# Optimization experiments

Hardware: AMD Instinct MI355X
Metric: run time of the kernel (lower is better)

## Reference

```python
import jax
import jax.numpy as jnp
from jax import lax
import numpy as np

D_MODEL = 4096
BATCH = 2
SEQ = 8192
DEPTH = 2

GRID_W = 64
CTX_LEN = 256
ROPE_THETA = 10000.0
Q_BLOCK = 128
EPS = 1e-6

GQA_HEADS = 16
GQA_KV_HEADS = 4
GQA_HEAD_DIM = 128
MLA_HEADS = 16
MLA_Q_LORA = 1024
MLA_KV_LORA = 512
MLA_NOPE = 128
MLA_ROPE = 64
MLA_V = 128
ATT_MIX = GQA_HEADS * GQA_HEAD_DIM + MLA_HEADS * MLA_V
ATT_SIZES = [GQA_HEADS * GQA_HEAD_DIM, GQA_KV_HEADS * GQA_HEAD_DIM, GQA_KV_HEADS * GQA_HEAD_DIM,
             MLA_Q_LORA, MLA_KV_LORA, MLA_ROPE]
ATT_IN = sum(ATT_SIZES) + ATT_MIX

GLA_HEADS = 6
GLA_DK = 256
GLA_DV = 512
GLA_GATE_RANK = 16
GLA_GATE_TAU = 16.0
GLA_CHUNK = 64
FNET_GROUPS = 4
FNET_DIM = 256
REC_MIX = GLA_HEADS * GLA_DV + FNET_GROUPS * FNET_DIM
REC_SIZES = [GLA_HEADS * GLA_DK, GLA_HEADS * GLA_DK, GLA_HEADS * GLA_DV,
             GLA_GATE_RANK, GLA_GATE_RANK, FNET_GROUPS * FNET_DIM]
REC_IN = sum(REC_SIZES) + REC_MIX

N_EVEN = (DEPTH + 1) // 2
N_ODD = DEPTH // 2


F32 = jnp.float32


def rms_norm(x, g):
    xf = x.astype(F32)
    y = xf * lax.rsqrt(jnp.mean(xf * xf, axis=-1, keepdims=True) + EPS)
    return (y * g.astype(F32)).astype(x.dtype)


def split_cols(p, sizes):
    return jnp.split(p, [int(s) for s in np.cumsum(sizes)], axis=-1)


def axial_rope(n, rot_dim):
    rows = n // GRID_W
    row = jnp.repeat(jnp.arange(rows, dtype=F32), GRID_W)
    col = jnp.tile(jnp.arange(GRID_W, dtype=F32), rows)
    quarter = rot_dim // 4
    inv_freq = ROPE_THETA ** (-jnp.arange(quarter, dtype=F32) / quarter)
    ang = jnp.concatenate([row[:, None] * inv_freq, col[:, None] * inv_freq], axis=-1)
    return jnp.cos(ang), jnp.sin(ang)


def apply_rope(x, rope):
    if rope is None:
        return x
    cos, sin = rope
    cos = cos[None, :, None, :]
    sin = sin[None, :, None, :]
    x1, x2 = jnp.split(x.astype(F32), 2, axis=-1)
    return jnp.concatenate([x1 * cos - x2 * sin, x1 * sin + x2 * cos], axis=-1).astype(x.dtype)


def block_attention(q, k, v, scale):
    b, sq, hkv, grp, dh = q.shape
    nb = sq // Q_BLOCK
    qb = q.reshape(b, nb, Q_BLOCK, hkv, grp, dh).transpose(1, 0, 2, 3, 4, 5)

    def one_block(qblk):
        s = jnp.einsum('bqhgd,bkhd->bhgqk', qblk, k, preferred_element_type=F32) * scale
        p = jax.nn.softmax(s, axis=-1).astype(v.dtype)
        return jnp.einsum('bhgqk,bkhd->bqhgd', p, v)

    o = lax.map(one_block, qb)
    return o.transpose(1, 0, 2, 3, 4, 5).reshape(b, sq, hkv * grp * v.shape[-1])


def attn_prep(h, w_in, qn_g, kn_g, cq_g, ckv_g, w_uq, w_ukv, rope_a, rope_b):
    b, s, _ = h.shape
    qa, ka, va, cq, ckv, kr, gate = split_cols(h @ w_in, ATT_SIZES)
    qa = apply_rope(rms_norm(qa.reshape(b, s, GQA_HEADS, GQA_HEAD_DIM), qn_g), rope_a)
    ka = apply_rope(rms_norm(ka.reshape(b, s, GQA_KV_HEADS, GQA_HEAD_DIM), kn_g), rope_a)
    va = va.reshape(b, s, GQA_KV_HEADS, GQA_HEAD_DIM)
    qb = (rms_norm(cq, cq_g) @ w_uq).reshape(b, s, MLA_HEADS, MLA_NOPE + MLA_ROPE)
    qb = jnp.concatenate([qb[..., :MLA_NOPE], apply_rope(qb[..., MLA_NOPE:], rope_b)], axis=-1)
    kv = (rms_norm(ckv, ckv_g) @ w_ukv).reshape(b, s, MLA_HEADS, MLA_NOPE + MLA_V)
    kr = apply_rope(kr.reshape(b, s, 1, MLA_ROPE), rope_b)
    kb = jnp.concatenate([kv[..., :MLA_NOPE], jnp.broadcast_to(kr, (b, s, MLA_HEADS, MLA_ROPE))], axis=-1)
    vb = kv[..., MLA_NOPE:]
    return qa, ka, va, qb, kb, vb, gate


def attn_mixer(h_lat, h_ctx, w_in, qn_g, kn_g, cq_g, ckv_g, w_uq, w_ukv, w_out, need_ctx):
    n = h_lat.shape[1]
    rope_a = axial_rope(n, GQA_HEAD_DIM)
    rope_b = axial_rope(n, MLA_ROPE)
    qa, ka, va, qb, kb, vb, g = attn_prep(h_lat, w_in, qn_g, kn_g, cq_g, ckv_g, w_uq, w_ukv, rope_a, rope_b)
    qa_c, ka_c, va_c, qb_c, kb_c, vb_c, g_c = attn_prep(h_ctx, w_in, qn_g, kn_g, cq_g, ckv_g, w_uq, w_ukv, None, None)
    group = GQA_HEADS // GQA_KV_HEADS

    def mix(qa, qb, ka, va, kb, vb, g):
        b, s = qa.shape[:2]
        oa = block_attention(qa.reshape(b, s, GQA_KV_HEADS, group, GQA_HEAD_DIM), ka, va, GQA_HEAD_DIM ** -0.5)
        ob = block_attention(qb.reshape(b, s, MLA_HEADS, 1, MLA_NOPE + MLA_ROPE), kb, vb,
                             (MLA_NOPE + MLA_ROPE) ** -0.5)
        y = jnp.concatenate([oa, ob], axis=-1) * jax.nn.silu(g)
        return y @ w_out

    out_lat = mix(qa, qb,
                  jnp.concatenate([ka, ka_c], axis=1), jnp.concatenate([va, va_c], axis=1),
                  jnp.concatenate([kb, kb_c], axis=1), jnp.concatenate([vb, vb_c], axis=1), g)
    out_ctx = mix(qa_c, qb_c, ka_c, va_c, kb_c, vb_c, g_c) if need_ctx else None
    return out_lat, out_ctx


def rec_prep(h, w_in, wg_f, bg_f, wg_b, bg_b):
    b, s, _ = h.shape
    q, k, v, gdf, gdb, u, gate = split_cols(h @ w_in, REC_SIZES)
    q = q.reshape(b, s, GLA_HEADS, GLA_DK) * (GLA_DK ** -0.5)
    k = k.reshape(b, s, GLA_HEADS, GLA_DK)
    v = v.reshape(b, s, GLA_HEADS, GLA_DV)

    def log_gate(gd, w, bias):
        z = (gd @ w + bias).astype(F32)
        return (jax.nn.log_sigmoid(z) / GLA_GATE_TAU).reshape(b, s, GLA_HEADS, GLA_DK)

    lf = log_gate(gdf, wg_f, bg_f)
    lb = log_gate(gdb, wg_b, bg_b)
    u = u.reshape(b, s, FNET_GROUPS, FNET_DIM)
    return q, k, v, lf, lb, u, gate


def gla_scan(q, k, v, lg, s0):
    b, s, h, dk = q.shape
    dv = v.shape[-1]
    nc = s // GLA_CHUNK

    def chunks(t):
        return t.reshape(b, nc, GLA_CHUNK, h, t.shape[-1]).transpose(1, 0, 3, 2, 4)

    mask = jnp.tril(jnp.ones((GLA_CHUNK, GLA_CHUNK), dtype=bool))

    def step(state, inp):
        qc, kc, vc, gc = inp
        qf = qc.astype(F32)
        kf = kc.astype(F32)
        vf = vc.astype(F32)
        cum = jnp.cumsum(gc, axis=2)
        o_inter = jnp.einsum('bhcd,bhde->bhce', qf * jnp.exp(cum), state)
        decay = jnp.exp(jnp.where(mask[:, :, None], cum[:, :, :, None, :] - cum[:, :, None, :, :], -jnp.inf))
        att = jnp.einsum('bhid,bhjd,bhijd->bhij', qf, kf, decay)
        o_intra = jnp.einsum('bhij,bhje->bhie', att, vf)
        last = cum[:, :, -1, :]
        state = jnp.exp(last)[..., None] * state + jnp.einsum(
            'bhcd,bhce->bhde', kf * jnp.exp(last[:, :, None, :] - cum), vf)
        return state, o_inter + o_intra

    state, o = lax.scan(step, s0, (chunks(q), chunks(k), chunks(v), chunks(lg)))
    o = o.transpose(1, 0, 3, 2, 4).reshape(b, s, h, dv).astype(v.dtype)
    return o, state


def gla_bidir(q, k, v, lf, lb, sf0, sb0):
    of, sf = gla_scan(q, k, v, lf, sf0)
    ob, sb = gla_scan(jnp.flip(q, 1), jnp.flip(k, 1), jnp.flip(v, 1), jnp.flip(lb, 1), sb0)
    return of + jnp.flip(ob, 1), sf, sb


def fourier_mix(u):
    return jnp.fft.fft2(u.astype(F32), axes=(1, 3), norm='ortho').real.astype(u.dtype)


def rec_mixer(h_lat, h_ctx, w_in, wg_f, bg_f, wg_b, bg_b, on_g, w_out, need_ctx):
    q, k, v, lf, lb, u, g = rec_prep(h_lat, w_in, wg_f, bg_f, wg_b, bg_b)
    qc, kc, vc, lfc, lbc, uc, gc = rec_prep(h_ctx, w_in, wg_f, bg_f, wg_b, bg_b)
    zero = jnp.zeros((h_ctx.shape[0], GLA_HEADS, GLA_DK, GLA_DV), F32)
    o_ctx, s_f, s_b = gla_bidir(qc, kc, vc, lfc, lbc, zero, zero)
    o_lat, _, _ = gla_bidir(q, k, v, lf, lb, s_f, s_b)

    def finish(o, u, g):
        b, s = o.shape[:2]
        o = rms_norm(o, on_g).reshape(b, s, GLA_HEADS * GLA_DV)
        f = fourier_mix(u).reshape(b, s, FNET_GROUPS * FNET_DIM)
        return (jnp.concatenate([o, f], axis=-1) * jax.nn.silu(g)) @ w_out

    out_lat = finish(o_lat, u, g)
    out_ctx = finish(o_ctx, uc, gc) if need_ctx else None
    return out_lat, out_ctx


def setup_inputs(seed: int = 0) -> dict:
    key = jax.random.key(seed)
    ks = iter(jax.random.split(key, 32))
    D = D_MODEL

    def nrm(shape, std):
        return jax.random.normal(next(ks), shape, jnp.float32) * std

    def gain(shape):
        return 1.0 + nrm(shape, 0.02)

    return {
        'x': nrm((BATCH, SEQ, D), 1.0),
        'c': nrm((BATCH, D), 1.0),
        'ctx': nrm((BATCH, CTX_LEN, D), 1.0),
        'c_ctx': nrm((D,), 1.0),
        'norm_g': gain((DEPTH, D)),
        'ada_w': nrm((DEPTH, D, 3 * D), 0.5 * D ** -0.5),
        'ada_b': nrm((DEPTH, 3 * D), 0.02),
        'att_w_in': nrm((N_EVEN, D, ATT_IN), D ** -0.5),
        'att_qn_g': gain((N_EVEN, GQA_HEAD_DIM)),
        'att_kn_g': gain((N_EVEN, GQA_HEAD_DIM)),
        'mla_cq_g': gain((N_EVEN, MLA_Q_LORA)),
        'mla_ckv_g': gain((N_EVEN, MLA_KV_LORA)),
        'mla_w_uq': nrm((N_EVEN, MLA_Q_LORA, MLA_HEADS * (MLA_NOPE + MLA_ROPE)), MLA_Q_LORA ** -0.5),
        'mla_w_ukv': nrm((N_EVEN, MLA_KV_LORA, MLA_HEADS * (MLA_NOPE + MLA_V)), MLA_KV_LORA ** -0.5),
        'att_w_out': nrm((N_EVEN, ATT_MIX, D), ATT_MIX ** -0.5),
        'rec_w_in': nrm((N_ODD, D, REC_IN), D ** -0.5),
        'gla_wg_f': nrm((N_ODD, GLA_GATE_RANK, GLA_HEADS * GLA_DK), GLA_GATE_RANK ** -0.5),
        'gla_bg_f': nrm((N_ODD, GLA_HEADS * GLA_DK), 0.1),
        'gla_wg_b': nrm((N_ODD, GLA_GATE_RANK, GLA_HEADS * GLA_DK), GLA_GATE_RANK ** -0.5),
        'gla_bg_b': nrm((N_ODD, GLA_HEADS * GLA_DK), 0.1),
        'gla_on_g': gain((N_ODD, GLA_DV)),
        'rec_w_out': nrm((N_ODD, REC_MIX, D), REC_MIX ** -0.5),
# ... rest of the reference not shown
```

## Files before the change

### kernel.hip

```cpp
#define MODE 4
#define ATT_PP 1
#define ATT_PP_PRIO 3
#define ATT_PP_PRIO_S 0
#include <hip/hip_runtime.h>
#include <cstdio>
#include <cstdint>
namespace fk {
#define LAS __attribute__((address_space(3)))
#define GAS __attribute__((address_space(1)))
typedef unsigned short bf16_t;
typedef short bf16x8 __attribute__((ext_vector_type(8)));
typedef short s16x4 __attribute__((ext_vector_type(4)));
typedef float f32x2 __attribute__((ext_vector_type(2)));
typedef float f32x4 __attribute__((ext_vector_type(4)));
typedef float f32x8 __attribute__((ext_vector_type(8)));
typedef float f32x16 __attribute__((ext_vector_type(16)));
typedef unsigned u32x2 __attribute__((ext_vector_type(2)));
typedef unsigned u32x4 __attribute__((ext_vector_type(4)));

constexpr int NWAVES = 8, NTHR = 512;
constexpr int D = 4096, NB = 2, S = 8192, CTX = 256, SB = S + CTX  , M = NB * SB  , NPANEL = M / 256  , PPB = SB / 256  ;
constexpr float EPS = 1e-6f;

__device__ __forceinline__ unsigned cvt_pk_bf16(float lo, float hi) { unsigned r; asm volatile("v_cvt_pk_bf16_f32 %0, %1, %2" : "=v"(r) : "v"(lo), "v"(hi)); return r; }
// ... 113 lines not shown
    unsigned voffA[2], voffB[2];
#pragma unroll
    for (int i = 0; i < 2; ++i) { int R, C; stage_rc(tid * 16 + i * 8192, R, C); const int Rb = Epi::PERM ? ((R & ~31) + perm32(R & 31)) : R;
        voffA[i] = (unsigned)(R * g.lda + C) * 2u; voffB[i] = (unsigned)(Rb * g.ldb + C) * 2u; }
    const size_t kstep = (size_t)(BK * 2);
    const size_t hstepA = (size_t)HALF * g.lda * 2, hstepB = (size_t)HALF * g.ldb * 2;
    const size_t tstepA = 2 * hstepA, tstepB = 2 * hstepB;
    const unsigned ldsw = (unsigned)wid * 1024u;
    const int aoff = lds_byte(wr * 64 + fr, fq * 8), boff = lds_byte(wc * 32 + fr, fq * 8);
#define PG8_SA(b, h) (((b) * 2 + (h)) * HTB)
#define PG8_SB(b, h) ((4 + (b) * 2 + (h)) * HTB)
#define PG8_STAGE(bufoff, gbase, voff) do { _Pragma("unroll") for (int _i = 0; _i < 2; ++_i) \
        __builtin_amdgcn_global_load_lds((const unsigned*)((const char*)(gbase) + (voff)[_i]), (LAS unsigned*)(lds + (bufoff) + ldsw + _i * 8192), 16, 0, 0); } while (0)
#define PG8_LDA(dst, b, h) do { _Pragma("unroll") for (int m = 0; m < 4; ++m) _Pragma("unroll") for (int k = 0; k < 2; ++k) dst[m][k] = *(const LAS bf16x8*)(lds + PG8_SA(b, h) + aoff + m * 2048 + k * 1024); } while (0)
#define PG8_LDB(dst, b, h) do { _Pragma("unroll") for (int n = 0; n < 2; ++n) _Pragma("unroll") for (int k = 0; k < 2; ++k) dst[n][k] = *(const LAS bf16x8*)(lds + PG8_SB(b, h) + boff + n * 2048 + k * 1024); } while (0)
#define PG8_MMA(ai, bj, At, Bt) do { __builtin_amdgcn_s_setprio(1); _Pragma("unroll") for (int m = 0; m < 4; ++m) _Pragma("unroll") for (int n = 0; n < 2; ++n) _Pragma("unroll") for (int k = 0; k < 2; ++k) \
        acc[ai][bj][m][n] = __builtin_amdgcn_mfma_f32_16x16x32_bf16(Bt[n][k], At[m][k], acc[ai][bj][m][n], 0, 0, 0); __builtin_amdgcn_s_setprio(0); } while (0)
#define PG8_WAIT_V(n) asm volatile("s_waitcnt vmcnt(" #n ")" ::: "memory")
#define PG8_WAIT_L(n) asm volatile("s_waitcnt lgkmcnt(" #n ")" ::: "memory")
#define PG8_BAR __builtin_amdgcn_s_barrier()
#define PG8_SCHED __builtin_amdgcn_sched_barrier(0)
    Unit cur, nxt; int ui = 0;
    if (!S.next(0, cur)) return;
    f32x4 acc[2][2][4][2];
#pragma unroll
    for (int a = 0; a < 2; ++a)
#pragma unroll
        for (int b = 0; b < 2; ++b)
#pragma unroll
            for (int m = 0; m < 4; ++m)
#pragma unroll
// ... 201 lines not shown
    LAS float* scr = (LAS float*)(F.lds + F.wave * 8448);
    const int gw = F.bid * NWAVES + F.wave - w0;
    for (int it = gw; it < 64 * 128; it += nw) { const int nb = it % 128, kb = it / 128; tr_item(a.in[21], 4096, 4096, (bf16_t*)(a.ws + WS_WO2), scr, kb * 64, nb * 32, F.lane, nb * 32 + (F.lane & 31), nullptr, 1.f); }
}
constexpr int FKP = 4224;
__device__ __forceinline__ void dm_gen(const Frame& F, bf16_t* dm, int w0, int nw) {
    for (int r = w0; r < 8192; r += nw) { const int half = r >> 12, k = r & 4095;
        for (int q = F.tid; q < FKP / 8; q += NTHR) { float v[8];
#pragma unroll
            for (int j = 0; j < 8; ++j) { const int kk = q * 8 + j; const float x = (float)((k * kk) & 8191) * (1.f / 8192.f);
                v[j] = half == 0 ? (kk <= 4096 ? __builtin_amdgcn_cosf(x) : 0.f) : ((kk >= 1 && kk <= 4095) ? __builtin_amdgcn_sinf(x) : 0.f); }
            u32x4 o; o.x = cvt_pk_bf16(v[0], v[1]); o.y = cvt_pk_bf16(v[2], v[3]); o.z = cvt_pk_bf16(v[4], v[5]); o.w = cvt_pk_bf16(v[6], v[7]);
            *(u32x4*)(dm + (size_t)r * FKP + q * 8) = o; }
    }
}
__device__ __forceinline__ void hnorm_phase(const Frame& F, const float* xlat, const float* xctx, const float* g, const float* modl, bf16_t* H) {
    LAS f32x4* MA = (LAS f32x4*)F.lds;
    __syncthreads();
    for (int i = F.tid; i < 3 * 1024; i += NTHR) { const int r = i >> 10, n4 = i & 1023;
        const f32x4 gg = *((const f32x4*)g + n4), scl = *((const f32x4*)(modl + (size_t)r * 12288 + D) + n4), sh = *((const f32x4*)(modl + (size_t)r * 12288) + n4);
        MA[(r * 2 + 0) * 1024 + n4] = gg * (scl + 1.f); MA[(r * 2 + 1) * 1024 + n4] = sh; }
    __syncthreads();
    const int base = F.bid * (M / 256);
    for (int i0 = F.wave; i0 < M / 256; i0 += 16) {
        const int rot = (F.bid * 5) % (M / 256);
        const bool hasB = (i0 + 8) < M / 256;
        const int mA = base + (i0 + rot) % (M / 256), mB = base + (i0 + 8 + rot) % (M / 256);
        const int bA = mA / SB, rA = mA % SB, bB = hasB ? mB / SB : bA, rB = hasB ? mB % SB : rA;
        const float* srcA = rA < S ? xlat + ((size_t)bA * S + rA) * D : xctx + ((size_t)bA * CTX + (rA - S)) * D;
        const float* srcB = rB < S ? xlat + ((size_t)bB * S + rB) * D : xctx + ((size_t)bB * CTX + (rB - S)) * D;
        const LAS f32x4* mA_ = MA + (rA < S ? bA : 2) * 2048 + F.lane; const LAS f32x4* mB_ = MA + (rB < S ? bB : 2) * 2048 + F.lane;
        const f32x4* xa = (const f32x4*)srcA + F.lane; const f32x4* xb = (const f32x4*)srcB + F.lane;
        f32x4 va[16], vb[16]; float sa = 0.f, sb = 0.f;
#pragma unroll
        for (int j = 0; j < 16; ++j) va[j] = __builtin_nontemporal_load(xa + 64 * j);
#pragma unroll
        for (int j = 0; j < 16; ++j) vb[j] = __builtin_nontemporal_load(xb + 64 * j);
#pragma unroll
        for (int j = 0; j < 16; ++j) sa += (va[j].x * va[j].x + va[j].y * va[j].y) + (va[j].z * va[j].z + va[j].w * va[j].w);
#pragma unroll
        for (int j = 0; j < 16; ++j) sb += (vb[j].x * vb[j].x + vb[j].y * vb[j].y) + (vb[j].z * vb[j].z + vb[j].w * vb[j].w);
        const float rsa = 1.0f / sqrtf(wave_sum(sa) * (1.f / D) + EPS), rsb = 1.0f / sqrtf(wave_sum(sb) * (1.f / D) + EPS);
        u32x2* oa = (u32x2*)(H + (size_t)mA * D) + F.lane; u32x2* ob = (u32x2*)(H + (size_t)(hasB ? mB : mA) * D) + F.lane;
#pragma unroll
        for (int j = 0; j < 16; ++j) {
            { const f32x4 h = va[j] * rsa * mA_[64 * j] + mA_[1024 + 64 * j]; u32x2 w; w.x = cvt_pk_bf16(h.x, h.y); w.y = cvt_pk_bf16(h.z, h.w); oa[64 * j] = w; }
            if (hasB) { const f32x4 h = vb[j] * rsb * mB_[64 * j] + mB_[1024 + 64 * j]; u32x2 w; w.x = cvt_pk_bf16(h.x, h.y); w.y = cvt_pk_bf16(h.z, h.w); ob[64 * j] = w; } }
    }
    __syncthreads();
}
__device__ __forceinline__ u32x4 pack8(const f32x4 a, const f32x4 b) { u32x4 w; w.x = cvt_pk_bf16(a[0], a[1]); w.y = cvt_pk_bf16(a[2], a[3]); w.z = cvt_pk_bf16(b[0], b[1]); w.w = cvt_pk_bf16(b[2], b[3]); return w; }
__device__ __forceinline__ f32x4 rope2(const f32x4 v, const f32x4 cs) {
    return (f32x4){v[0] * cs[0] - v[1] * cs[1], v[0] * cs[1] + v[1] * cs[0], v[2] * cs[2] - v[3] * cs[3], v[2] * cs[3] + v[3] * cs[2]};
}
struct EpiL0 {
    static constexpr bool PERM = true;
    bf16_t* A1; bf16_t* CQKV; bf16_t* G0; bf16_t* KRb; float* SSQ; const float* qn_g; const float* kn_g; const float* ropeA; const float* ropeB; LAS float* X;
    __device__ __forceinline__ void operator()(const f32x4 (&acc)[2][2][4][2], const Unit& u, int wr, int wc, int fr, int fq) const {
        const int pn = u.pn, pb = u.pm % PPB; const bool lat = pb < 32;
        const int rowl0 = wr * 64 + fr; const size_t row0 = (size_t)u.pm * 256 + rowl0; const int cl = wc * 32 + 8 * fq;
        if (pn < 10) {
            const float* g = pn < 8 ? qn_g : kn_g; f32x4 gv[2];
#pragma unroll
// ... 174 lines not shown
            for (int n = 0; n < 2; ++n) gv[bj][n] = *(const f32x4*)(gt + col0 + bj * 128 + n * 16);
#pragma unroll
        for (int ai = 0; ai < 2; ++ai)
#pragma unroll
            for (int m = 0; m < 4; ++m) { const size_t off = (size_t)(ai * 128 + rowl0 + 16 * m) * D + col0;
#pragma unroll
                for (int bj = 0; bj < 2; ++bj)
#pragma unroll
                    for (int n = 0; n < 2; ++n) { const f32x4 xs = *(const f32x4*)(src + off + bj * 128 + n * 16); const f32x4 h = xs + gv[bj][n] * acc[ai][bj][m][n];
                        u32x2 w; w.x = cvt_pk_bf16(h.x, h.y); w.y = cvt_pk_bf16(h.z, h.w); *(u32x2*)(dst + off + bj * 128 + n * 16) = w; }
                if (m & 1) asm volatile("" ::: "memory"); }
    }
};

#ifndef ATT_PP_PRIO
#define ATT_PP_PRIO 1
#endif
#ifndef ATT_PP_PRIO_S
#define ATT_PP_PRIO_S 0
#endif
#ifndef ATT_PVSM_A
#define ATT_PVSM_A 0
#endif
#ifndef ATT_PVSM_B
#define ATT_PVSM_B 0
#endif
#ifndef ATT_PRIO
#define ATT_PRIO 0
#endif
namespace att {
using bf16 = unsigned short;
// ... 102 lines not shown
}

struct VFrag { s16x4 l0, h0, l1, h1, l2, h2, l3, h3; };
template <int D0> __device__ __forceinline__ void pv_rd(VFrag& f, int vb) {
  f.l0 = tr_read<v_rd_off(D0, 0, 0)>(vb); f.h0 = tr_read<v_rd_off(D0, 0, 1)>(vb); f.l1 = tr_read<v_rd_off(D0, 1, 0)>(vb); f.h1 = tr_read<v_rd_off(D0, 1, 1)>(vb);
  f.l2 = tr_read<v_rd_off(D0, 2, 0)>(vb); f.h2 = tr_read<v_rd_off(D0, 2, 1)>(vb); f.l3 = tr_read<v_rd_off(D0, 3, 0)>(vb); f.h3 = tr_read<v_rd_off(D0, 3, 1)>(vb);
}
__device__ __forceinline__ void pv_mm(f32x16& od, const VFrag& f, bf16x8 pa0, bf16x8 pa1, bf16x8 pa2, bf16x8 pa3) {
#define PK(L, H) (bf16x8){L[0], L[1], L[2], L[3], H[0], H[1], H[2], H[3]}
  od = __builtin_amdgcn_mfma_f32_32x32x16_bf16(pa0, PK(f.l0, f.h0), od, 0, 0, 0);
  od = __builtin_amdgcn_mfma_f32_32x32x16_bf16(pa1, PK(f.l1, f.h1), od, 0, 0, 0);
  od = __builtin_amdgcn_mfma_f32_32x32x16_bf16(pa2, PK(f.l2, f.h2), od, 0, 0, 0);
  od = __builtin_amdgcn_mfma_f32_32x32x16_bf16(pa3, PK(f.l3, f.h3), od, 0, 0, 0);
#undef PK
}
#define PVWAIT() do { asm volatile("s_waitcnt lgkmcnt(0)" ::: "memory"); SBAR(); } while (0)
template <int DQK> __device__ __forceinline__ void pv_sm(f32x16* o, int vb, bf16x8 pa0, bf16x8 pa1, bf16x8 pa2, bf16x8 pa3, f32x16& p0, f32x16& p1, float& m_reg, float& mn, float& alpha) {
  constexpr float SCALE = DQK == 128 ? 0.088388347648318440f : 0.072168783648703220f;
  constexpr float C = SCALE * 1.4426950408889634f;
  VFrag f;
  pv_rd<0>(f, vb); PVWAIT();
  pv_mm(o[0], f, pa0, pa1, pa2, pa3); pv_rd<1>(f, vb);
  float pmax = p0[0]; for (int r = 1; r < 16; ++r) pmax = fmaxf(pmax, p0[r]); for (int r = 0; r < 16; ++r) pmax = fmaxf(pmax, p1[r]);
  { auto rr = __builtin_amdgcn_permlane32_swap(__float_as_uint(pmax), __float_as_uint(pmax), false, false);
    pmax = fmaxf(__uint_as_float(rr[0]), __uint_as_float(rr[1])); }
  if (__builtin_expect(__all(pmax - m_reg <= THR / SCALE), 1)) { mn = m_reg; alpha = 1.f; }
  else { mn = fmaxf(m_reg, pmax); alpha = __builtin_amdgcn_exp2f((m_reg - mn) * C); m_reg = mn; }
  float mnC = -mn * C; PIN(mnC); PIN(alpha);
  PVWAIT();
  pv_mm(o[1], f, pa0, pa1, pa2, pa3); pv_rd<2>(f, vb);
  { const f32x2 CC = {C, C}, MM = {mnC, mnC};
// ... 292 lines not shown
#pragma unroll
        for (int j = 0; j < 4; ++j) { const float lo = __uint_as_float(ov[i][j] << 16) * __uint_as_float(gv[i][j] << 16), hi2 = __uint_as_float(ov[i][j] & 0xffff0000u) * __uint_as_float(gv[i][j] & 0xffff0000u); w[j] = cvtpk(lo, hi2); }
        *(u32x4*)(Yw + (long)(4 * (4 * hf + i)) * LDO) = w; }
      asm volatile("" ::: "memory"); }
  }
  __syncthreads();
#undef DMAK
#undef DMAV
#undef GLDS
#undef RESC
}

template <typename TQ, int LDQ, int LDK, int LDO, int DQK, int LDK2, int SDEPTH, int NQR>
__device__ __forceinline__ void attn_dense_body_pp(const TQ* __restrict__ Qb, const bf16* __restrict__ Kh, const bf16* __restrict__ K2h, const bf16* __restrict__ Vh,
                                                bf16* __restrict__ Ob, const bf16* __restrict__ Gb, int seq, char* lds) {
  constexpr size_t SHM_K = 64 * DQK * 2; constexpr bool X = DQK == 192; constexpr bool PVSM = X ? (ATT_PVSM_B != 0) : (ATT_PVSM_A != 0);
  using St = Stage<bf16>; using SQ = Stage<TQ>;
  int tid_o = threadIdx.x; asm volatile("" : "+v"(tid_o));
  const int tid = tid_o, wid = __builtin_amdgcn_readfirstlane(tid >> 6), lane = tid & 63, r32 = lane & 31, hi = lane >> 5;
  bf16* V_lds = (bf16*)lds; bf16* K_lds = (bf16*)(lds + 3 * SHM_V);
  float* ws = (float*)(lds + 3 * SHM_V + 4 * SHM_K) + wid * 64; float* li_l = ws; float* al_l = ws + 32;
  float m_reg = -1e30f, l_reg = 0; f32x16 o[4] = {}; bf16x8 qr[NQR]; char* qx = lds + 3 * SHM_V + 4 * SHM_K + 2048 + wid * ((DQK / 16 - NQR) * 1024) + lane * 16;
  const TQ* Qw = Qb + (long)(wid * QBLK + r32) * LDQ + hi * 8;
#pragma unroll
  for (int d0 = 0; d0 < NQR; ++d0) qr[d0] = SQ::tobf(SQ::ld8(Qw + d0 * 16));
#pragma unroll
  for (int d0 = NQR; d0 < DQK / 16; ++d0) *reinterpret_cast<bf16x8*>(qx + (d0 - NQR) * 1024) = SQ::tobf(SQ::ld8(Qw + d0 * 16));
  const int vb0 = (int)(uintptr_t)V_lds + v_rd_base(lane);
  const unsigned ldsK = (unsigned)(uintptr_t)K_lds + wid * 1024u, ldsV = (unsigned)(uintptr_t)V_lds + wid * 1024u;
  const char* kg = (const char*)Kh; const char* vg = (const char*)Vh;
  unsigned koff = 0; const char* kp[3] = {nullptr, nullptr, nullptr}; unsigned kst[3] = {0, 0, 0};
  if constexpr (!X) { const int krow = 4 * wid + (lane >> 4); koff = (unsigned)(krow * (LDK * 2) + (((lane & 15) ^ KSWZK(krow, 256)) << 4)); }
  else {
#pragma unroll
    for (int i = 0; i < 3; ++i) { const int P = (wid + 8 * i) * 64 + lane, row = P / 24, slot = P - row * 24, cb = slot ^ KSWZK(row, 384);
      if (cb < 16) { kp[i] = (const char*)Kh + (size_t)row * (LDK * 2) + cb * 16; kst[i] = 64 * LDK * 2; }
      else { kp[i] = (const char*)K2h + (size_t)row * (LDK2 * 2) + (cb - 16) * 16; kst[i] = 64 * LDK2 * 2; } } }
  unsigned voff; { const int st = 2 * wid + (lane >> 5), kk = (st >> 2) * 8 + ((lane & 31) >> 2), k = (kk & ~0xC) | ((kk & 4) << 1) | ((kk & 8) >> 1), c = (st & 3) * 32 + (lane & 3) * 8;
    voff = (unsigned)(k * (LDK * 2) + c * 2); }
#define GLDS(g, l) __builtin_amdgcn_global_load_lds((const unsigned*)(g), (LAS unsigned*)(l), 16, 0, 0)
#define DMAK(bi) do { const unsigned kd_ = ldsK + (bi) * (unsigned)SHM_K; \
    if constexpr (!X) { GLDS(kg + koff, kd_); GLDS(kg + 32 * LDK * 2 + koff, kd_ + 8192); kg += 64 * LDK * 2; } \
    else { _Pragma("unroll") for (int i_ = 0; i_ < 3; ++i_) { GLDS(kp[i_], kd_ + i_ * 8192); kp[i_] += kst[i_]; } } } while (0)
#define DMAV(bi) do { const unsigned vd_ = ldsV + (bi) * (unsigned)SHM_V; GLDS(vg + voff, vd_); GLDS(vg + 32 * LDK * 2 + voff, vd_ + 8192); vg += 64 * LDK * 2; } while (0)
#define RESC(a) do { if (__any((a) < 1.f)) { if (hi == 0) al_l[r32] = (a); asm volatile("s_waitcnt lgkmcnt(0)" ::: "memory"); \
    for (int d = 0; d < 4; ++d) for (int r = 0; r < 16; ++r) o[d][r] *= al_l[crow(r, hi)]; } } while (0)
  f32x16 p0, p1; float mn, al; bf16x8 pa0, pa1, pa2, pa3; const int NT = seq / KVBLK; const int grp = wid >> 2;
  DMAK(0); DMAV(0); DMAK(1); DMAV(1); DMAK(2); asm volatile("s_waitcnt vmcnt(0)" ::: "memory"); __syncthreads();
  qkt<DQK, NQR>(p0, p1, K_lds, qr, r32, hi, qx);
  partialSM<DQK>(p0, p1, m_reg, mn, al); finishSM(p0, p1, al, l_reg, pa0, pa1, pa2, pa3);
  if (grp) __syncthreads();
  int vcur = 0, vnxt = 1, vwr = 2;
#define MSEG(t, FULL) do { __builtin_amdgcn_s_setprio(ATT_PP_PRIO); \
    if (FULL || (t) + 3 < NT) DMAK(((t) + 3) & 3); if (FULL || (t) + 2 < NT) DMAV(vwr); \
    SBAR(); if (FULL || (t) + 1 < NT) qkt<DQK, NQR>(p0, p1, (bf16*)((char*)K_lds + (((t) + 1) & 3) * SHM_K), qr, r32, hi, qx); \
    pv_d0(o, vb0 + vcur * (int)SHM_V, pa0, pa1, pa2, pa3); \
    if (FULL || (t) + 3 < NT) { if constexpr (X) asm volatile("s_waitcnt vmcnt(5)" ::: "memory"); else asm volatile("s_waitcnt vmcnt(4)" ::: "memory"); } \
    else if ((t) + 2 < NT) asm volatile("s_waitcnt vmcnt(2)" ::: "memory"); else asm volatile("s_waitcnt vmcnt(0)" ::: "memory"); \
    __syncthreads(); { const int c_ = vcur; vcur = vnxt; vnxt = vwr; vwr = c_; } } while (0)
#define SSEG(t, FULL) do { __builtin_amdgcn_s_setprio(ATT_PP_PRIO_S); \
    if (FULL || (t) + 1 < NT) { partialSM<DQK>(p0, p1, m_reg, mn, al); RESC(al); finishSM(p0, p1, al, l_reg, pa0, pa1, pa2, pa3); } \
    __syncthreads(); } while (0)
  int t = 0;
  for (; t + 3 < NT; ++t) { MSEG(t, 1); SSEG(t, 1); }
  for (; t < NT; ++t) { MSEG(t, 0); SSEG(t, 0); }
  if (!grp) __syncthreads();
#undef MSEG
#undef SSEG
  if (hi == 0) li_l[r32] = l_reg; asm volatile("s_waitcnt lgkmcnt(0)" ::: "memory");
  float rli[16];
#pragma unroll
  for (int r = 0; r < 16; ++r) rli[r] = __builtin_amdgcn_rcpf(li_l[crow(r, hi)]);
  __syncthreads();
  {
    char* ep = lds + wid * 8704;
    int lane_e = hi * 4 * 272 + r32 * 2; asm volatile("" : "+v"(lane_e));
#pragma unroll
    for (int r = 0; r < 16; ++r) { const int ro = ((r & 3) + 8 * (r >> 2)) * 272;
#pragma unroll
      for (int d0 = 0; d0 < 4; ++d0) *(unsigned short*)(ep + lane_e + ro + d0 * 64) = (unsigned short)(cvtpk(o[d0][r] * rli[r], 0.f) & 0xffffu); }
    asm volatile("s_waitcnt lgkmcnt(0)" ::: "memory");
// ... 522 lines not shown
                *(LAS u32x2*)(lds + SC_OST + (s & 1) * 8704 + (16 * tt + c) * 272 + wid * 32 + g * 8) = w; } }
            else if (!(a.var & 96)) { bf16_t* orow = O + ((size_t)b * SB + 32 * ci + c) * 3072 + h * 512 + esl * EW + be * 128 + 16 * wid + 4 * g;
#pragma unroll
              for (int tt = 0; tt < 2; ++tt) { u32x2 w; w.x = cvt_pk_bf16(oT[tt][0], oT[tt][1]); w.y = cvt_pk_bf16(oT[tt][2], oT[tt][3]); *(u32x2*)(orow + (size_t)(16 * tt) * 3072) = w; } }
#pragma unroll
            for (int t = 0; t < 8; ++t) St[be][t] = __builtin_amdgcn_mfma_f32_16x16x32_bf16(kf[t], vf[be], St[be][t] * gmv[t], 0, 0, 0);
        }
    }
    __builtin_amdgcn_s_waitcnt(0x0F70); __syncthreads();
    if constexpr (NBE == 1 && SCAN_OSTAGE) { const int cp = SC_CI(NC2 - 1); const int row = F.tid >> 4, ch = F.tid & 15;
        const u32x4 w = *(const LAS u32x4*)(lds + SC_OST + ((NC2 - 1) & 1) * 8704 + row * 272 + ch * 16);
        *(u32x4*)(O + ((size_t)b * SB + 32 * cp + row) * 3072 + h * 512 + esl * EW + ch * 8) = w; __syncthreads(); }
#undef SC_CI
#undef SC_DMA
}
template <int NBE>
__device__ __forceinline__ void gla_scan_wg_pp(const Frame& F, const Args& a, int dir, int b, int h, int dhalf, int esl) {
    constexpr int SC_OST = 136192;
    constexpr int SC_QT = 0, SC_KT = 8192, SC_VT = 16384, SC_AT = SC_VT + 8192 * NBE, SC_GAM = SC_AT + 2048, SC_STAGE = SC_GAM + 512, SC_NS = NBE == 2 ? 4 : 5, EW = 128 * NBE;
    unsigned char* ws = a.ws;
    const bf16_t* QT = (const bf16_t*)(ws + WS_QT); const bf16_t* KT = (const bf16_t*)(ws + WS_KT); const bf16_t* AT = (const bf16_t*)(ws + WS_AT); const float* GAM = (const float*)(ws + WS_GAM);
    const bf16_t* VT = (const bf16_t*)(ws + WS_VT);
    bf16_t* O = (bf16_t*)(ws + (dir ? (dhalf ? WS_O11 : WS_O10) : (dhalf ? WS_O01 : WS_O00)));
    const int lane = F.lane, wid = F.wave, c = lane & 15, g = lane >> 4;
    LAS unsigned char* lds = F.lds;
    unsigned qsrc, ksrc, vsrc[NBE], asrc;
    { const int P = wid * 64 + lane;
      { const int r = P >> 4, sp = P & 15; qsrc = (unsigned)(dhalf * 4096 + r * 128 + (sp ^ (r & 15)) * 8); }
      { const int dd = P >> 2, sp = P & 3; ksrc = (unsigned)(dhalf * 4096 + dd * 32 + (sp ^ swz4((dd >> 2) & 3)) * 8); }
#pragma unroll
// ... 19 lines not shown
        if (wid < 2) __builtin_amdgcn_global_load_lds((const unsigned*)(AT + x_ * 1024 + asrc), (LAS unsigned*)(lds + so_ + SC_AT + wid * 1024), 16, 0, 0); \
        if (wid == 2) { if (lane < 32) __builtin_amdgcn_global_load_lds((const unsigned*)(GAM + x_ * 256 + dhalf * 128 + lane * 4), (LAS unsigned*)(lds + so_ + SC_GAM), 16, 0, 0); } } while (0)
    const int grp = wid >> 2, fl = grp ? 1 : 2;
    const int frow = F.tid >> 4, fch = F.tid & 15;
    __syncthreads();
#pragma unroll
    for (int p = 0; p < SC_NS - 1; ++p) SC_DMA(p, SC_CI(p));
    __builtin_amdgcn_s_waitcnt(0x0F70); __syncthreads();
    if (grp) __builtin_amdgcn_s_barrier();
#define SC_WAIT(s_) do { if ((s_) < SC_NS) __builtin_amdgcn_s_waitcnt(0x0F70); else if (wid < 3) __builtin_amdgcn_s_waitcnt(0x4F70); else __builtin_amdgcn_s_waitcnt(0x0F7D); } while (0)
#define SC_FLUSH(st_) do { const int cp_ = SC_CI(st_); \
        const u32x4 w_ = *(const LAS u32x4*)(lds + SC_OST + ((st_) & 1) * 8704 + frow * 272 + fch * 16); \
        *(u32x4*)(O + ((size_t)b * SB + 32 * cp_ + frow) * 3072 + h * 512 + esl * EW + fch * 8) = w_; } while (0)
    for (int s = 0; s < NC2; ++s) {
        const int ci = SC_CI(s); const int so = (s % SC_NS) * SC_STAGE;
        { const int sn = s + SC_NS - 1; const int cn = SC_CI(sn < NC2 ? sn : NC2 - 1); SC_DMA(sn % SC_NS, cn); }
        if (s >= fl) SC_FLUSH(s - fl);
        bf16x8 vf, qf[4][2], af[2], kf[8]; f32x4 gmv[8];
        vf = *(const LAS bf16x8*)(lds + so + v_rd);
#pragma unroll
        for (int ks = 0; ks < 4; ++ks) { const int chk = ((4 * ks + g) ^ c) * 16;
#pragma unroll
            for (int tt = 0; tt < 2; ++tt) qf[ks][tt] = *(const LAS bf16x8*)(lds + so + SC_QT + q_rd + tt * 4096 + chk); }
        if (dhalf == 0) {
#pragma unroll
            for (int tt = 0; tt < 2; ++tt) af[tt] = *(const LAS bf16x8*)(lds + so + a_rd + tt * 1024); }
#pragma unroll
        for (int t = 0; t < 8; ++t) { kf[t] = *(const LAS bf16x8*)(lds + so + k_rd + t * 1024); gmv[t] = *(const LAS f32x4*)(lds + so + g_rd + t * 64); }
        if (grp) SC_WAIT(s);
        LDS_WAIT();
        __builtin_amdgcn_s_barrier(); asm volatile("" ::: "memory");
        __builtin_amdgcn_sched_barrier(0);
        {
            f32x4 oT[2] = {(f32x4){0.f, 0.f, 0.f, 0.f}, (f32x4){0.f, 0.f, 0.f, 0.f}};
#pragma unroll
            for (int ks = 0; ks < 4; ++ks) {
                u32x4 aw; aw.x = cvt_pk_bf16(St[0][2 * ks][0], St[0][2 * ks][1]); aw.y = cvt_pk_bf16(St[0][2 * ks][2], St[0][2 * ks][3]);
                aw.z = cvt_pk_bf16(St[0][2 * ks + 1][0], St[0][2 * ks + 1][1]); aw.w = cvt_pk_bf16(St[0][2 * ks + 1][2], St[0][2 * ks + 1][3]);
                const bf16x8 Af = *reinterpret_cast<bf16x8*>(&aw);
#pragma unroll
                for (int tt = 0; tt < 2; ++tt) oT[tt] = __builtin_amdgcn_mfma_f32_16x16x32_bf16(Af, qf[ks][tt], oT[tt], 0, 0, 0); }
            if (dhalf == 0) {
#pragma unroll
                for (int tt = 0; tt < 2; ++tt) oT[tt] = __builtin_amdgcn_mfma_f32_16x16x32_bf16(vf, af[tt], oT[tt], 0, 0, 0); }
#pragma unroll
            for (int tt = 0; tt < 2; ++tt) { u32x2 w; w.x = cvt_pk_bf16(oT[tt][0], oT[tt][1]); w.y = cvt_pk_bf16(oT[tt][2], oT[tt][3]);
                *(LAS u32x2*)(lds + SC_OST + (s & 1) * 8704 + (16 * tt + c) * 272 + wid * 32 + g * 8) = w; }
#pragma unroll
            for (int t = 0; t < 8; ++t) St[0][t] = __builtin_amdgcn_mfma_f32_16x16x32_bf16(kf[t], vf, St[0][t] * gmv[t], 0, 0, 0);
        }
        if (!grp) SC_WAIT(s);
        LDS_WAIT();
        __builtin_amdgcn_s_barrier(); asm volatile("" ::: "memory");
    }
    if (!grp) __builtin_amdgcn_s_barrier();
    __builtin_amdgcn_s_waitcnt(0x0F70); __syncthreads();
    if (!grp) SC_FLUSH(NC2 - 2);
    SC_FLUSH(NC2 - 1);
    __builtin_amdgcn_s_waitcnt(0x0F70); __syncthreads();
#undef SC_WAIT
#undef SC_FLUSH
#undef SC_CI
#undef SC_DMA
}
}
namespace fk {
constexpr int NPHASE = 14;
#ifndef SCAN_PP
#define SCAN_PP 0
#endif
// ... 180 lines not shown
```

Baseline: 7.475 ms.

## Pipeline K reads in attention, move DMA to softmax stage, pipeline hnorm, scan priorities

```diff
diff --git a/kernel.hip b/kernel.hip
--- a/kernel.hip
+++ b/kernel.hip
@@ -1,7 +1,5 @@
 #define MODE 4
 #define ATT_PP 1
-#define ATT_PP_PRIO 3
-#define ATT_PP_PRIO_S 0
 #include <hip/hip_runtime.h>
 #include <cstdio>
 #include <cstdint>
@@ -151,7 +149,10 @@
         __builtin_amdgcn_global_load_lds((const unsigned*)((const char*)(gbase) + (voff)[_i]), (LAS unsigned*)(lds + (bufoff) + ldsw + _i * 8192), 16, 0, 0); } while (0)
 #define PG8_LDA(dst, b, h) do { _Pragma("unroll") for (int m = 0; m < 4; ++m) _Pragma("unroll") for (int k = 0; k < 2; ++k) dst[m][k] = *(const LAS bf16x8*)(lds + PG8_SA(b, h) + aoff + m * 2048 + k * 1024); } while (0)
 #define PG8_LDB(dst, b, h) do { _Pragma("unroll") for (int n = 0; n < 2; ++n) _Pragma("unroll") for (int k = 0; k < 2; ++k) dst[n][k] = *(const LAS bf16x8*)(lds + PG8_SB(b, h) + boff + n * 2048 + k * 1024); } while (0)
-#define PG8_MMA(ai, bj, At, Bt) do { __builtin_amdgcn_s_setprio(1); _Pragma("unroll") for (int m = 0; m < 4; ++m) _Pragma("unroll") for (int n = 0; n < 2; ++n) _Pragma("unroll") for (int k = 0; k < 2; ++k) \
+#ifndef GEMM_PRIO
+#define GEMM_PRIO 1
+#endif
+#define PG8_MMA(ai, bj, At, Bt) do { __builtin_amdgcn_s_setprio(GEMM_PRIO); _Pragma("unroll") for (int m = 0; m < 4; ++m) _Pragma("unroll") for (int n = 0; n < 2; ++n) _Pragma("unroll") for (int k = 0; k < 2; ++k) \
         acc[ai][bj][m][n] = __builtin_amdgcn_mfma_f32_16x16x32_bf16(Bt[n][k], At[m][k], acc[ai][bj][m][n], 0, 0, 0); __builtin_amdgcn_s_setprio(0); } while (0)
 #define PG8_WAIT_V(n) asm volatile("s_waitcnt vmcnt(" #n ")" ::: "memory")
 #define PG8_WAIT_L(n) asm volatile("s_waitcnt lgkmcnt(" #n ")" ::: "memory")
@@ -383,6 +384,9 @@
             *(u32x4*)(dm + (size_t)r * FKP + q * 8) = o; }
     }
 }
+#ifndef HNORM_PIPE
+#define HNORM_PIPE 1
+#endif
 __device__ __forceinline__ void hnorm_phase(const Frame& F, const float* xlat, const float* xctx, const float* g, const float* modl, bf16_t* H) {
     LAS f32x4* MA = (LAS f32x4*)F.lds;
     __syncthreads();
@@ -390,6 +394,32 @@
         const f32x4 gg = *((const f32x4*)g + n4), scl = *((const f32x4*)(modl + (size_t)r * 12288 + D) + n4), sh = *((const f32x4*)(modl + (size_t)r * 12288) + n4);
         MA[(r * 2 + 0) * 1024 + n4] = gg * (scl + 1.f); MA[(r * 2 + 1) * 1024 + n4] = sh; }
     __syncthreads();
+#if HNORM_PIPE
+    const int base = F.bid * (M / 256);
+    const int rot = (F.bid * 5) % (M / 256);
+    const int nrows = (M / 256 - F.wave + 7) >> 3;
+#define HN_ROW(k_) (base + (F.wave + 8 * (k_) + rot) % (M / 256))
+#define HN_LOAD(V, k_) do { const int m_ = HN_ROW(k_); const int b_ = m_ / SB, r_ = m_ % SB; \
+        const float* s_ = r_ < S ? xlat + ((size_t)b_ * S + r_) * D : xctx + ((size_t)b_ * CTX + (r_ - S)) * D; const f32x4* x_ = (const f32x4*)s_ + F.lane; \
+        _Pragma("unroll") for (int j = 0; j < 16; ++j) V[j] = __builtin_nontemporal_load(x_ + 64 * j); } while (0)
+#define HN_PROC(V, k_) do { const int m_ = HN_ROW(k_); const int b_ = m_ / SB, r_ = m_ % SB; const LAS f32x4* mm_ = MA + (r_ < S ? b_ : 2) * 2048 + F.lane; float s_ = 0.f; \
+        _Pragma("unroll") for (int j = 0; j < 16; ++j) s_ += (V[j].x * V[j].x + V[j].y * V[j].y) + (V[j].z * V[j].z + V[j].w * V[j].w); \
+        const float rs_ = 1.0f / sqrtf(wave_sum(s_) * (1.f / D) + EPS); u32x2* o_ = (u32x2*)(H + (size_t)m_ * D) + F.lane; \
+        _Pragma("unroll") for (int j = 0; j < 16; ++j) { const f32x4 h = V[j] * rs_ * mm_[64 * j] + mm_[1024 + 64 * j]; u32x2 w; w.x = cvt_pk_bf16(h.x, h.y); w.y = cvt_pk_bf16(h.z, h.w); o_[64 * j] = w; } } while (0)
+    {
+        f32x4 va[16], vb[16];
+        HN_LOAD(va, 0);
+        for (int k = 0; k < nrows; k += 2) {
+            if (k + 1 < nrows) HN_LOAD(vb, k + 1);
+            HN_PROC(va, k);
+            if (k + 2 < nrows) HN_LOAD(va, k + 2);
+            if (k + 1 < nrows) HN_PROC(vb, k + 1);
+        }
+    }
+#undef HN_ROW
+#undef HN_LOAD
+#undef HN_PROC
+#else
     const int base = F.bid * (M / 256);
     for (int i0 = F.wave; i0 < M / 256; i0 += 16) {
         const int rot = (F.bid * 5) % (M / 256);
@@ -416,6 +446,7 @@
             { const f32x4 h = va[j] * rsa * mA_[64 * j] + mA_[1024 + 64 * j]; u32x2 w; w.x = cvt_pk_bf16(h.x, h.y); w.y = cvt_pk_bf16(h.z, h.w); oa[64 * j] = w; }
             if (hasB) { const f32x4 h = vb[j] * rsb * mB_[64 * j] + mB_[1024 + 64 * j]; u32x2 w; w.x = cvt_pk_bf16(h.x, h.y); w.y = cvt_pk_bf16(h.z, h.w); ob[64 * j] = w; } }
     }
+#endif
     __syncthreads();
 }
 __device__ __forceinline__ u32x4 pack8(const f32x4 a, const f32x4 b) { u32x4 w; w.x = cvt_pk_bf16(a[0], a[1]); w.y = cvt_pk_bf16(a[2], a[3]); w.z = cvt_pk_bf16(b[0], b[1]); w.w = cvt_pk_bf16(b[2], b[3]); return w; }
@@ -620,7 +651,49 @@
 };
 
 #ifndef ATT_PP_PRIO
-#define ATT_PP_PRIO 1
+#define ATT_PP_PRIO 3
+#endif
+#ifndef ATT_PP_PVPIPE
+#define ATT_PP_PVPIPE 0
+#endif
+#ifndef ATT_PP_PVFIRST
+#define ATT_PP_PVFIRST 0
+#endif
+#ifndef ATT_PP_SPLITSM
+#define ATT_PP_SPLITSM 0
+#endif
+#ifndef ATT_PP_DMAS_A
+#define ATT_PP_DMAS_A 1
+#endif
+#ifndef ATT_PP_DMAS_B
+#define ATT_PP_DMAS_B 0
+#endif
+#ifndef ATT_PP_KPIPE
+#define ATT_PP_KPIPE 1
+#endif
+#ifndef ATT_PP_VPIPE
+#define ATT_PP_VPIPE 0
+#endif
+#ifndef ATT_PP_PVS
+#define ATT_PP_PVS 0
+#endif
+#ifndef ATT_PP_DMAHI
+#define ATT_PP_DMAHI 1
+#endif
+#ifndef ATT_PP_DMAMID
+#define ATT_PP_DMAMID 0
+#endif
+#ifndef ATT_PP_DMAHOOK
+#define ATT_PP_DMAHOOK 0
+#endif
+#ifndef ATT_PP_KDEPTH_B
+#define ATT_PP_KDEPTH_B 4
+#endif
+#ifndef ATT_PP_KDEPTH
+#define ATT_PP_KDEPTH 4
+#endif
+#ifndef ATT_PP_RAWBAR
+#define ATT_PP_RAWBAR 0
 #endif
 #ifndef ATT_PP_PRIO_S
 #define ATT_PP_PRIO_S 0
@@ -753,7 +826,40 @@
   od = __builtin_amdgcn_mfma_f32_32x32x16_bf16(pa3, PK(f.l3, f.h3), od, 0, 0, 0);
 #undef PK
 }
+template <int N> __device__ __forceinline__ void lgk_wait() { asm volatile("s_waitcnt lgkmcnt(%0)" :: "i"(N) : "memory"); }
+struct NoHook { __device__ __forceinline__ void operator()() const {} };
+template <int DQK, int VPRE = 0, typename HOOK = NoHook> __device__ __forceinline__ void qkt_pipe(f32x16& p0, f32x16& p1, int kb, int y, int hi, const bf16x8* qr, VFrag* vf0 = nullptr, int vb = 0, HOOK hook = HOOK()) {
+  constexpr int ND = DQK / 16, KP = DQK * 2, DEPTH = DQK == 192 ? ATT_PP_KDEPTH_B : ATT_PP_KDEPTH;
+  bf16x8 b0[ND], b1[ND];
+  p0 = f32x16{}; p1 = f32x16{};
+#define KRD_(d) do { const int ad_ = kb + ((((d) * 32) + hi * 16) ^ y); asm volatile("ds_read_b128 %0, %1" : "=v"(b0[d]) : "v"(ad_) : "memory"); \
+    asm volatile("ds_read_b128 %0, %1 offset:%2" : "=v"(b1[d]) : "v"(ad_), "i"(32 * KP) : "memory"); } while (0)
+#pragma unroll
+  for (int d = 0; d < DEPTH; ++d) KRD_(d);
+  hook();
+#pragma unroll
+  for (int d = 0; d < ND; ++d) {
+    constexpr int dummy = 0; (void)dummy;
+    const int young = (d + DEPTH - 1 < ND - 1 ? d + DEPTH - 1 : ND - 1) - d;
+    const bool vfly = VPRE != 0 && d + DEPTH > ND;
+    if (!vfly) { if (young >= 7) lgk_wait<14>(); else if (young == 6) lgk_wait<12>(); else if (young == 5) lgk_wait<10>(); else if (young == 4) lgk_wait<8>(); else if (young == 3) lgk_wait<6>(); else if (young == 2) lgk_wait<4>(); else if (young == 1) lgk_wait<2>(); else lgk_wait<0>(); }
+    else { if (young >= 3) lgk_wait<14>(); else if (young == 2) lgk_wait<12>(); else if (young == 1) lgk_wait<10>(); else lgk_wait<8>(); }
+    SBAR();
+    p0 = __builtin_amdgcn_mfma_f32_32x32x16_bf16(b0[d], qr[d], p0, 0, 0, 0);
+    p1 = __builtin_amdgcn_mfma_f32_32x32x16_bf16(b1[d], qr[d], p1, 0, 0, 0);
+    if (d + DEPTH < ND) KRD_(d + DEPTH);
+    if (VPRE != 0 && d + DEPTH == ND) pv_rd<0>(*vf0, vb);
+  }
+#undef KRD_
+}
 #define PVWAIT() do { asm volatile("s_waitcnt lgkmcnt(0)" ::: "memory"); SBAR(); } while (0)
+__device__ __forceinline__ void pv_cont(f32x16* o, int vb, VFrag& fa, bf16x8 pa0, bf16x8 pa1, bf16x8 pa2, bf16x8 pa3) {
+  VFrag fb;
+  pv_rd<1>(fb, vb); lgk_wait<8>(); SBAR(); pv_mm(o[0], fa, pa0, pa1, pa2, pa3);
+  pv_rd<2>(fa, vb); lgk_wait<8>(); SBAR(); pv_mm(o[1], fb, pa0, pa1, pa2, pa3);
+  pv_rd<3>(fb, vb); lgk_wait<8>(); SBAR(); pv_mm(o[2], fa, pa0, pa1, pa2, pa3);
+  lgk_wait<0>(); SBAR(); pv_mm(o[3], fb, pa0, pa1, pa2, pa3); SBAR();
+}
 template <int DQK> __device__ __forceinline__ void pv_sm(f32x16* o, int vb, bf16x8 pa0, bf16x8 pa1, bf16x8 pa2, bf16x8 pa3, f32x16& p0, f32x16& p1, float& m_reg, float& mn, float& alpha) {
   constexpr float SCALE = DQK == 128 ? 0.088388347648318440f : 0.072168783648703220f;
   constexpr float C = SCALE * 1.4426950408889634f;
@@ -1076,7 +1182,7 @@
 template <typename TQ, int LDQ, int LDK, int LDO, int DQK, int LDK2, int SDEPTH, int NQR>
 __device__ __forceinline__ void attn_dense_body_pp(const TQ* __restrict__ Qb, const bf16* __restrict__ Kh, const bf16* __restrict__ K2h, const bf16* __restrict__ Vh,
                                                 bf16* __restrict__ Ob, const bf16* __restrict__ Gb, int seq, char* lds) {
-  constexpr size_t SHM_K = 64 * DQK * 2; constexpr bool X = DQK == 192; constexpr bool PVSM = X ? (ATT_PVSM_B != 0) : (ATT_PVSM_A != 0);
+  constexpr size_t SHM_K = 64 * DQK * 2; constexpr bool X = DQK == 192; constexpr bool DMAS = X ? (ATT_PP_DMAS_B != 0) : (ATT_PP_DMAS_A != 0); constexpr bool PVS = DMAS && (ATT_PP_PVS != 0);
   using St = Stage<bf16>; using SQ = Stage<TQ>;
   int tid_o = threadIdx.x; asm volatile("" : "+v"(tid_o));
   const int tid = tid_o, wid = __builtin_amdgcn_readfirstlane(tid >> 6), lane = tid & 63, r32 = lane & 31, hi = lane >> 5;
@@ -1089,6 +1195,7 @@
 #pragma unroll
   for (int d0 = NQR; d0 < DQK / 16; ++d0) *reinterpret_cast<bf16x8*>(qx + (d0 - NQR) * 1024) = SQ::tobf(SQ::ld8(Qw + d0 * 16));
   const int vb0 = (int)(uintptr_t)V_lds + v_rd_base(lane);
+  const int kb0 = (int)(uintptr_t)K_lds + r32 * (DQK * 2), ky = KSWZK(r32, DQK * 2) << 4;
   const unsigned ldsK = (unsigned)(uintptr_t)K_lds + wid * 1024u, ldsV = (unsigned)(uintptr_t)V_lds + wid * 1024u;
   const char* kg = (const char*)Kh; const char* vg = (const char*)Vh;
   unsigned koff = 0; const char* kp[3] = {nullptr, nullptr, nullptr}; unsigned kst[3] = {0, 0, 0};
@@ -1111,22 +1218,57 @@
   DMAK(0); DMAV(0); DMAK(1); DMAV(1); DMAK(2); asm volatile("s_waitcnt vmcnt(0)" ::: "memory"); __syncthreads();
   qkt<DQK, NQR>(p0, p1, K_lds, qr, r32, hi, qx);
   partialSM<DQK>(p0, p1, m_reg, mn, al); finishSM(p0, p1, al, l_reg, pa0, pa1, pa2, pa3);
-  if (grp) __syncthreads();
-  int vcur = 0, vnxt = 1, vwr = 2;
+#if ATT_PP_RAWBAR
+#define PPBAR() do { asm volatile("" ::: "memory"); __builtin_amdgcn_s_barrier(); asm volatile("" ::: "memory"); } while (0)
+#else
+#define PPBAR() __syncthreads()
+#endif
+  if (grp) PPBAR();
+  int vcur = 0, vnxt = 1, vwr = 2, vlast = 0;
 #define MSEG(t, FULL) do { __builtin_amdgcn_s_setprio(ATT_PP_PRIO); \
-    if (FULL || (t) + 3 < NT) DMAK(((t) + 3) & 3); if (FULL || (t) + 2 < NT) DMAV(vwr); \
-    SBAR(); if (FULL || (t) + 1 < NT) qkt<DQK, NQR>(p0, p1, (bf16*)((char*)K_lds + (((t) + 1) & 3) * SHM_K), qr, r32, hi, qx); \
-    pv_d0(o, vb0 + vcur * (int)SHM_V, pa0, pa1, pa2, pa3); \
-    if (FULL || (t) + 3 < NT) { if constexpr (X) asm volatile("s_waitcnt vmcnt(5)" ::: "memory"); else asm volatile("s_waitcnt vmcnt(4)" ::: "memory"); } \
-    else if ((t) + 2 < NT) asm volatile("s_waitcnt vmcnt(2)" ::: "memory"); else asm volatile("s_waitcnt vmcnt(0)" ::: "memory"); \
-    __syncthreads(); { const int c_ = vcur; vcur = vnxt; vnxt = vwr; vwr = c_; } } while (0)
-#define SSEG(t, FULL) do { __builtin_amdgcn_s_setprio(ATT_PP_PRIO_S); \
-    if (FULL || (t) + 1 < NT) { partialSM<DQK>(p0, p1, m_reg, mn, al); RESC(al); finishSM(p0, p1, al, l_reg, pa0, pa1, pa2, pa3); } \
-    __syncthreads(); } while (0)
+    if constexpr (!DMAS && ATT_PP_DMAMID == 0 && ATT_PP_DMAHOOK == 0) { if (FULL || (t) + 3 < NT) DMAK(((t) + 3) & 3); if (FULL || (t) + 2 < NT) DMAV(vwr); } \
+    SBAR(); \
+    if constexpr (ATT_PP_PVPIPE != 0) { const int vb_ = vb0 + vcur * (int)SHM_V; VFrag fa_, fb_; \
+      pv_rd<0>(fa_, vb_); pv_rd<1>(fb_, vb_);                     \
+      if (FULL || (t) + 1 < NT) qkt<DQK, NQR>(p0, p1, (bf16*)((char*)K_lds + (((t) + 1) & 3) * SHM_K), qr, r32, hi, qx); \
+      asm volatile("s_waitcnt lgkmcnt(8)" ::: "memory"); SBAR(); pv_mm(o[0], fa_, pa0, pa1, pa2, pa3); pv_rd<2>(fa_, vb_); \
+      asm volatile("s_waitcnt lgkmcnt(8)" ::: "memory"); SBAR(); pv_mm(o[1], fb_, pa0, pa1, pa2, pa3); pv_rd<3>(fb_, vb_); \
+      asm volatile("s_waitcnt lgkmcnt(8)" ::: "memory"); SBAR(); pv_mm(o[2], fa_, pa0, pa1, pa2, pa3); \
+      asm volatile("s_waitcnt lgkmcnt(0)" ::: "memory"); SBAR(); pv_mm(o[3], fb_, pa0, pa1, pa2, pa3); SBAR(); } \
+    else if constexpr (ATT_PP_PVFIRST != 0) { pv_d0(o, vb0 + vcur * (int)SHM_V, pa0, pa1, pa2, pa3); \
+      if (FULL || (t) + 1 < NT) qkt<DQK, NQR>(p0, p1, (bf16*)((char*)K_lds + (((t) + 1) & 3) * SHM_K), qr, r32, hi, qx); SBAR(); } \
+    else if constexpr (ATT_PP_SPLITSM != 0) { if (FULL || (t) + 1 < NT) { qkt<DQK, NQR>(p0, p1, (bf16*)((char*)K_lds + (((t) + 1) & 3) * SHM_K), qr, r32, hi, qx); \
+        pv_sm<DQK>(o, vb0 + vcur * (int)SHM_V, pa0, pa1, pa2, pa3, p0, p1, m_reg, mn, al); }        \
+      else pv_d0(o, vb0 + vcur * (int)SHM_V, pa0, pa1, pa2, pa3); } \
+    else if constexpr (ATT_PP_KPIPE != 0 && ATT_PP_VPIPE != 0 && NQR == DQK / 16) { const int vb_ = vb0 + vcur * (int)SHM_V; \
+      if (FULL || (t) + 1 < NT) { VFrag fa_; qkt_pipe<DQK, 1>(p0, p1, kb0 + (((t) + 1) & 3) * (int)SHM_K, ky, hi, qr, &fa_, vb_); pv_cont(o, vb_, fa_, pa0, pa1, pa2, pa3); } \
+      else pv_d0(o, vb_, pa0, pa1, pa2, pa3); } \
+    else if constexpr (ATT_PP_KPIPE != 0 && PVS && NQR == DQK / 16) { if (FULL || (t) + 1 < NT) qkt_pipe<DQK>(p0, p1, kb0 + (((t) + 1) & 3) * (int)SHM_K, ky, hi, qr); \
+      { const int vb_ = vb0 + vcur * (int)SHM_V; pv_one<0>(o[0], vb_, pa0, pa1, pa2, pa3); pv_one<1>(o[1], vb_, pa0, pa1, pa2, pa3); pv_one<2>(o[2], vb_, pa0, pa1, pa2, pa3); vlast = vb_; } } \
+    else if constexpr (ATT_PP_KPIPE != 0 && !DMAS && ATT_PP_DMAHOOK != 0 && NQR == DQK / 16) { \
+      auto hook_ = [&]() { if (FULL || (t) + 3 < NT) DMAK(((t) + 3) & 3); if (FULL || (t) + 2 < NT) DMAV(vwr); }; \
+      if (FULL || (t) + 1 < NT) qkt_pipe<DQK, 0>(p0, p1, kb0 + (((t) + 1) & 3) * (int)SHM_K, ky, hi, qr, nullptr, 0, hook_); else hook_(); \
+      pv_d0(o, vb0 + vcur * (int)SHM_V, pa0, pa1, pa2, pa3); } \
+    else if constexpr (ATT_PP_KPIPE != 0 && NQR == DQK / 16) { if (FULL || (t) + 1 < NT) qkt_pipe<DQK>(p0, p1, kb0 + (((t) + 1) & 3) * (int)SHM_K, ky, hi, qr); \
+      if constexpr (!DMAS && ATT_PP_DMAMID != 0) { if (FULL || (t) + 3 < NT) DMAK(((t) + 3) & 3); if (FULL || (t) + 2 < NT) DMAV(vwr); SBAR(); }     \
+      pv_d0(o, vb0 + vcur * (int)SHM_V, pa0, pa1, pa2, pa3); } \
+    else { if (FULL || (t) + 1 < NT) qkt<DQK, NQR>(p0, p1, (bf16*)((char*)K_lds + (((t) + 1) & 3) * SHM_K), qr, r32, hi, qx); \
+      pv_d0(o, vb0 + vcur * (int)SHM_V, pa0, pa1, pa2, pa3); } \
+    if constexpr (!DMAS) { if (FULL || (t) + 3 < NT) { if constexpr (X) asm volatile("s_waitcnt vmcnt(5)" ::: "memory"); else asm volatile("s_waitcnt vmcnt(4)" ::: "memory"); } \
+    else if ((t) + 2 < NT) asm volatile("s_waitcnt vmcnt(2)" ::: "memory"); else asm volatile("s_waitcnt vmcnt(0)" ::: "memory"); } \
+    PPBAR(); { const int c_ = vcur; vcur = vnxt; vnxt = vwr; vwr = c_; } } while (0)
+#define SSEG(t, FULL) do { if constexpr (!DMAS || ATT_PP_DMAHI == 0) __builtin_amdgcn_s_setprio(ATT_PP_PRIO_S); \
+    if constexpr (ATT_PP_KPIPE != 0 && PVS && NQR == DQK / 16) { pv_one<3>(o[3], vlast, pa0, pa1, pa2, pa3); SBAR(); } \
+    if constexpr (DMAS) { if (FULL || (t) + 3 < NT) DMAK(((t) + 3) & 3); if (FULL || (t) + 2 < NT) DMAV(vnxt); if constexpr (ATT_PP_DMAHI != 0) { SBAR(); __builtin_amdgcn_s_setprio(ATT_PP_PRIO_S); } }     \
+    if (FULL || (t) + 1 < NT) { if constexpr (ATT_PP_SPLITSM == 0) partialSM<DQK>(p0, p1, m_reg, mn, al); RESC(al); finishSM(p0, p1, al, l_reg, pa0, pa1, pa2, pa3); } \
+    if constexpr (DMAS) asm volatile("s_waitcnt vmcnt(0)" ::: "memory"); \
+    PPBAR(); } while (0)
   int t = 0;
   for (; t + 3 < NT; ++t) { MSEG(t, 1); SSEG(t, 1); }
   for (; t < NT; ++t) { MSEG(t, 0); SSEG(t, 0); }
-  if (!grp) __syncthreads();
+  if (!grp) PPBAR();
+  __builtin_amdgcn_s_setprio(0);
+#undef PPBAR
 #undef MSEG
 #undef SSEG
   if (hi == 0) li_l[r32] = l_reg; asm volatile("s_waitcnt lgkmcnt(0)" ::: "memory");
@@ -1679,6 +1821,12 @@
 #undef SC_CI
 #undef SC_DMA
 }
+#ifndef SCAN_PP_PRIO_R
+#define SCAN_PP_PRIO_R 0
+#endif
+#ifndef SCAN_PP_PRIO_C
+#define SCAN_PP_PRIO_C 3
+#endif
 template <int NBE>
 __device__ __forceinline__ void gla_scan_wg_pp(const Frame& F, const Args& a, int dir, int b, int h, int dhalf, int esl) {
     constexpr int SC_OST = 136192;
@@ -1728,6 +1876,7 @@
         *(u32x4*)(O + ((size_t)b * SB + 32 * cp_ + frow) * 3072 + h * 512 + esl * EW + fch * 8) = w_; } while (0)
     for (int s = 0; s < NC2; ++s) {
         const int ci = SC_CI(s); const int so = (s % SC_NS) * SC_STAGE;
+        __builtin_amdgcn_s_setprio(SCAN_PP_PRIO_R);
         { const int sn = s + SC_NS - 1; const int cn = SC_CI(sn < NC2 ? sn : NC2 - 1); SC_DMA(sn % SC_NS, cn); }
         if (s >= fl) SC_FLUSH(s - fl);
         bf16x8 vf, qf[4][2], af[2], kf[8]; f32x4 gmv[8];
@@ -1745,6 +1894,7 @@
         LDS_WAIT();
         __builtin_amdgcn_s_barrier(); asm volatile("" ::: "memory");
         __builtin_amdgcn_sched_barrier(0);
+        __builtin_amdgcn_s_setprio(SCAN_PP_PRIO_C);
         {
             f32x4 oT[2] = {(f32x4){0.f, 0.f, 0.f, 0.f}, (f32x4){0.f, 0.f, 0.f, 0.f}};
 #pragma unroll
@@ -1768,6 +1918,7 @@
         __builtin_amdgcn_s_barrier(); asm volatile("" ::: "memory");
     }
     if (!grp) __builtin_amdgcn_s_barrier();
+    __builtin_amdgcn_s_setprio(0);
     __builtin_amdgcn_s_waitcnt(0x0F70); __syncthreads();
     if (!grp) SC_FLUSH(NC2 - 2);
     SC_FLUSH(NC2 - 1);
```

After: 7.354 ms. About the same (-1.6%).
